# Performance work log

Hardware: AMD Instinct MI355X
Metric: run time of the kernel (lower is better)

## Reference

```python
import math
import jax
import jax.numpy as jnp
from jax import lax
import numpy as np

D_MODEL = 1024
BATCH = 2
SEQ = 8192
DEPTH = 2

HEAD_DIM = 64
ROPE_THETA = 10000.0
NORM_EPS = 1e-6
PLE_DIM = 256
BLOCK = 128

A_HEADS = 8
IDX_HEADS = 8
IDX_DIM = 64
TOPK_MAX = 256

B_HEADS = 8
B_KV_HEADS = 2
B_WINDOW = 128

C_HEADS = 8
C_PATTERNS = ((128, 1), (512, 4), (2048, 16))

D_HEADS = 4
D_QK_DIM = 64
D_V_DIM = 128

A_WIDTH = A_HEADS * HEAD_DIM
B_WIDTH = B_HEADS * HEAD_DIM
C_WIDTH = C_HEADS * HEAD_DIM
D_WIDTH = D_HEADS * D_V_DIM

EVEN_SPLITS = (A_WIDTH, HEAD_DIM, HEAD_DIM, IDX_HEADS * IDX_DIM, IDX_DIM, IDX_HEADS, A_WIDTH,
               B_WIDTH, B_KV_HEADS * HEAD_DIM, B_KV_HEADS * HEAD_DIM, B_WIDTH)
ODD_SPLITS = (C_WIDTH, C_WIDTH, C_WIDTH, C_WIDTH,
              D_HEADS * 2 * D_QK_DIM, D_HEADS * 2 * D_QK_DIM, D_WIDTH, D_WIDTH)


def _rms_norm(x, gain):
    xf = x.astype(jnp.float32)
    y = xf * lax.rsqrt(jnp.mean(xf * xf, axis=-1, keepdims=True) + NORM_EPS)
    return (y * gain.astype(jnp.float32)).astype(x.dtype)


def _rope(x, pos):
    half = x.shape[-1] // 2
    inv = ROPE_THETA ** (-jnp.arange(half, dtype=jnp.float32) / half)
    ang = pos.astype(jnp.float32)[:, None] * inv[None, :]
    cos = jnp.cos(ang)[None, :, None, :]
    sin = jnp.sin(ang)[None, :, None, :]
    xf = x.astype(jnp.float32)
    x1, x2 = xf[..., :half], xf[..., half:]
    return jnp.concatenate([x1 * cos - x2 * sin, x2 * cos + x1 * sin], axis=-1).astype(x.dtype)


def _split(h, sizes):
    offs = np.cumsum(sizes)[:-1].tolist()
    return jnp.split(h, offs, axis=-1)


def _to_blocks(x):
    b, s = x.shape[:2]
    x = x.reshape((b, s // BLOCK, BLOCK) + x.shape[2:])
    return jnp.moveaxis(x, 1, 0)


def _from_blocks(x):
    x = jnp.moveaxis(x, 0, 1)
    return x.reshape((x.shape[0], x.shape[1] * x.shape[2]) + x.shape[3:])


def _dsa_attention(q, k, v, q_idx, k_idx, w_idx):
    bsz, seq = q.shape[:2]
    top_k = min(TOPK_MAX, seq // 4)
    key_pos = jnp.arange(seq)
    bidx = jnp.arange(bsz)[:, None, None]
    scale = HEAD_DIM ** -0.5
    idx_scale = (IDX_HEADS * IDX_DIM) ** -0.5

    def block(args):
        qb, qib, wib, start = args
        t = start + jnp.arange(BLOCK)
        causal = key_pos[None, :] <= t[:, None]
        rel = jax.nn.relu(jnp.einsum('bqhd,bsd->bqhs', qib, k_idx,
                                     preferred_element_type=jnp.float32))
        score = jnp.einsum('bqhs,bqh->bqs', rel, wib.astype(jnp.float32)) * idx_scale
        score = jnp.where(causal[None], score, -jnp.inf)
        _, sel = lax.top_k(score, top_k)
        valid = sel <= t[None, :, None]
        kg = k[bidx, sel]
        vg = v[bidx, sel]
        s = jnp.einsum('bqhd,bqkd->bqhk', qb, kg, preferred_element_type=jnp.float32) * scale
        s = jnp.where(valid[:, :, None, :], s, -jnp.inf)
        pr = jax.nn.softmax(s, axis=-1).astype(v.dtype)
        return jnp.einsum('bqhk,bqkd->bqhd', pr, vg)

    starts = jnp.arange(seq // BLOCK) * BLOCK
    out = lax.map(block, (_to_blocks(q), _to_blocks(q_idx), _to_blocks(w_idx), starts))
    return _from_blocks(out)


def _sliding_window_sink_attention(q, k, v, sinks):
    bsz, seq = q.shape[:2]
    nb = seq // BLOCK
    grp = B_HEADS // B_KV_HEADS
    scale = HEAD_DIM ** -0.5
    qb = q.reshape(bsz, nb, BLOCK, B_KV_HEADS, grp, HEAD_DIM)

    def band(x):
        xb = x.reshape(bsz, nb, BLOCK, B_KV_HEADS, HEAD_DIM)
        prev = jnp.pad(xb, ((0, 0), (1, 0), (0, 0), (0, 0), (0, 0)))[:, :-1]
        return jnp.concatenate([prev, xb], axis=2)

    kb, vb = band(k), band(v)
    s = jnp.einsum('bnqkgd,bnskd->bnkgqs', qb, kb, preferred_element_type=jnp.float32) * scale
    qi = jnp.arange(BLOCK)[:, None]
    kj = jnp.arange(2 * BLOCK)[None, :]
    dist = qi + BLOCK - kj
    in_win = (dist >= 0) & (dist < B_WINDOW)
    mask = in_win[None] & ((jnp.arange(nb)[:, None, None] > 0) | (kj[None] >= BLOCK))
    s = jnp.where(mask[None, :, None, None], s, -jnp.inf)
    sink = sinks.astype(jnp.float32).reshape(1, 1, B_KV_HEADS, grp, 1, 1)
    m = jnp.maximum(jnp.max(s, axis=-1, keepdims=True), sink)
    e = jnp.exp(s - m)
    denom = jnp.sum(e, axis=-1, keepdims=True) + jnp.exp(sink - m)
    pr = (e / denom).astype(v.dtype)
    o = jnp.einsum('bnkgqs,bnskd->bnqkgd', pr, vb)
    return o.reshape(bsz, seq, B_HEADS, HEAD_DIM)


def _dilated_attention(q, k, v):
    seq = q.shape[1]
    scale = HEAD_DIM ** -0.5

    def block(args):
        qb, start = args
        t = start + jnp.arange(BLOCK)
        lses, outs = [], []
        for window, dilation in C_PATTERNS:
            n_keys = window // dilation + 1
            idx = t[:, None] - dilation * jnp.arange(n_keys)[None, :]
            valid = idx >= 0
            idx = jnp.maximum(idx, 0)
            kg = k[:, idx]
            vg = v[:, idx]
            s = jnp.einsum('bqhd,bqnhd->bqhn', qb, kg, preferred_element_type=jnp.float32) * scale
            s = jnp.where(valid[None, :, None, :], s, -jnp.inf)
            m = jnp.max(s, axis=-1, keepdims=True)
            e = jnp.exp(s - m)
            den = jnp.sum(e, axis=-1, keepdims=True)
            o = jnp.einsum('bqhn,bqnhd->bqhd', e.astype(v.dtype), vg,
                           preferred_element_type=jnp.float32) / den
            lses.append(m[..., 0] + jnp.log(den[..., 0]))
            outs.append(o)
        wts = jax.nn.softmax(jnp.stack(lses, axis=0), axis=0)
        comb = jnp.sum(wts[..., None] * jnp.stack(outs, axis=0), axis=0)
        return comb.astype(q.dtype)

    starts = jnp.arange(seq // BLOCK) * BLOCK
    return _from_blocks(lax.map(block, (_to_blocks(q), starts)))


def _diff_attention(q, k, v, lam, sub_gain, lambda_init):
    seq = q.shape[1]
    key_pos = jnp.arange(seq)
    scale = D_QK_DIM ** -0.5

    def block(args):
        qb, start = args
        t = start + jnp.arange(BLOCK)
        s = jnp.einsum('bqhcd,bshcd->bhcqs', qb, k, preferred_element_type=jnp.float32) * scale
        causal = key_pos[None, :] <= t[:, None]
        s = jnp.where(causal, s, -jnp.inf)
        pr = jax.nn.softmax(s, axis=-1)
        a = pr[:, :, 0] - lam * pr[:, :, 1]
        return jnp.einsum('bhqs,bshd->bqhd', a.astype(v.dtype), v)

    starts = jnp.arange(seq // BLOCK) * BLOCK
    o = _from_blocks(lax.map(block, (_to_blocks(q), starts)))
    return _rms_norm(o, sub_gain) * (1.0 - lambda_init)


def _even_layer(h, pos, w_in, w_out, a_q_gain, a_k_gain, idx_k_gain, b_q_gain, b_k_gain, b_sinks):
    bsz, seq, _ = h.shape
    aq, ak, av, iq, ik, iw, ag, bq, bk, bv, bg = _split(h @ w_in, EVEN_SPLITS)
    aq = _rope(_rms_norm(aq.reshape(bsz, seq, A_HEADS, HEAD_DIM), a_q_gain), pos)
    ak = _rope(_rms_norm(ak.reshape(bsz, seq, 1, HEAD_DIM), a_k_gain), pos)[:, :, 0]
    iq = _rope(iq.reshape(bsz, seq, IDX_HEADS, IDX_DIM), pos)
    ik = _rope(_rms_norm(ik.reshape(bsz, seq, 1, IDX_DIM), idx_k_gain), pos)[:, :, 0]
    oa = _dsa_attention(aq, ak, av, iq, ik, iw)
    bq = _rope(_rms_norm(bq.reshape(bsz, seq, B_HEADS, HEAD_DIM), b_q_gain), pos)
    bk = _rope(_rms_norm(bk.reshape(bsz, seq, B_KV_HEADS, HEAD_DIM), b_k_gain), pos)
    bv = bv.reshape(bsz, seq, B_KV_HEADS, HEAD_DIM)
    ob = _sliding_window_sink_attention(bq, bk, bv, b_sinks)
    ya = oa.reshape(bsz, seq, A_WIDTH) * jax.nn.silu(ag)
    yb = ob.reshape(bsz, seq, B_WIDTH) * jax.nn.silu(bg)
    return jnp.concatenate([ya, yb], axis=-1) @ w_out


def _odd_layer(h, pos, w_in, w_out, c_q_gain, c_k_gain, d_q_gain, d_k_gain,
               lq1, lk1, lq2, lk2, sub_gain, lambda_init):
    bsz, seq, _ = h.shape
    cq, ck, cv, cg, dq, dk, dv, dg = _split(h @ w_in, ODD_SPLITS)
    cq = _rope(_rms_norm(cq.reshape(bsz, seq, C_HEADS, HEAD_DIM), c_q_gain), pos)
    ck = _rope(_rms_norm(ck.reshape(bsz, seq, C_HEADS, HEAD_DIM), c_k_gain), pos)
    cv = cv.reshape(bsz, seq, C_HEADS, HEAD_DIM)
    oc = _dilated_attention(cq, ck, cv)
    dq = _rms_norm(dq.reshape(bsz, seq, 2 * D_HEADS, D_QK_DIM), d_q_gain)
    dk = _rms_norm(dk.reshape(bsz, seq, 2 * D_HEADS, D_QK_DIM), d_k_gain)
    dq = _rope(dq, pos).reshape(bsz, seq, D_HEADS, 2, D_QK_DIM)
    dk = _rope(dk, pos).reshape(bsz, seq, D_HEADS, 2, D_QK_DIM)
    dv = dv.reshape(bsz, seq, D_HEADS, D_V_DIM)
    f32 = jnp.float32
    lam = (jnp.exp(jnp.sum(lq1.astype(f32) * lk1.astype(f32)))
           - jnp.exp(jnp.sum(lq2.astype(f32) * lk2.astype(f32))) + lambda_init)
    od = _diff_attention(dq, dk, dv, lam, sub_gain, lambda_init)
    yc = oc.reshape(bsz, seq, C_WIDTH) * jax.nn.silu(cg)
    yd = od.reshape(bsz, seq, D_WIDTH) * jax.nn.silu(dg)
    return jnp.concatenate([yc, yd], axis=-1) @ w_out


def setup_inputs(seed: int = 0) -> dict:
    key = jax.random.key(seed)
    ks = jax.random.split(key, 25)
    n_even = (DEPTH + 1) // 2
    n_odd = DEPTH // 2

    def nrm(k, shape, scale):
        return jax.random.normal(k, shape, jnp.float32) * scale

    def gain(k, shape):
        return 1.0 + 0.02 * jax.random.normal(k, shape, jnp.float32)

    even_out = A_WIDTH + B_WIDTH
    odd_out = C_WIDTH + D_WIDTH
    return {
        'x': nrm(ks[0], (BATCH, SEQ, D_MODEL), 1.0),
        'p': nrm(ks[1], (DEPTH, BATCH, SEQ, PLE_DIM), 1.0),
        'norm_gain': gain(ks[2], (DEPTH, D_MODEL)),
        'w_in_even': nrm(ks[3], (n_even, D_MODEL, sum(EVEN_SPLITS)), D_MODEL ** -0.5),
        'w_out_even': nrm(ks[4], (n_even, even_out, D_MODEL), even_out ** -0.5),
        'a_q_gain': gain(ks[5], (n_even, HEAD_DIM)),
        'a_k_gain': gain(ks[6], (n_even, HEAD_DIM)),
        'idx_k_gain': gain(ks[7], (n_even, IDX_DIM)),
        'b_q_gain': gain(ks[8], (n_even, HEAD_DIM)),
        'b_k_gain': gain(ks[9], (n_even, HEAD_DIM)),
        'b_sinks': nrm(ks[10], (n_even, B_HEADS), 0.5),
        'w_in_odd': nrm(ks[11], (n_odd, D_MODEL, sum(ODD_SPLITS)), D_MODEL ** -0.5),
        'w_out_odd': nrm(ks[12], (n_odd, odd_out, D_MODEL), odd_out ** -0.5),
        'c_q_gain': gain(ks[13], (n_odd, HEAD_DIM)),
        'c_k_gain': gain(ks[14], (n_odd, HEAD_DIM)),
        'd_q_gain': gain(ks[15], (n_odd, D_QK_DIM)),
        'd_k_gain': gain(ks[16], (n_odd, D_QK_DIM)),
        'd_lambda_q1': nrm(ks[17], (n_odd, D_QK_DIM), 0.1),
        'd_lambda_k1': nrm(ks[18], (n_odd, D_QK_DIM), 0.1),
        'd_lambda_q2': nrm(ks[19], (n_odd, D_QK_DIM), 0.1),
        'd_lambda_k2': nrm(ks[20], (n_odd, D_QK_DIM), 0.1),
        'd_subln_gain': gain(ks[21], (n_odd, D_V_DIM)),
        'ple_norm_gain': gain(ks[22], (DEPTH, D_MODEL)),
        'w_ple_gate': nrm(ks[23], (DEPTH, D_MODEL, D_MODEL), D_MODEL ** -0.5),
        'w_ple_proj': nrm(ks[24], (DEPTH, PLE_DIM, D_MODEL), PLE_DIM ** -0.5),
    }


def reference(x, p, norm_gain, w_in_even, w_out_even, a_q_gain, a_k_gain, idx_k_gain,
# ... rest of the reference not shown
```

## Files before the change

kernel.hip:

```cpp
#include <hip/hip_runtime.h>
#include <hip/hip_cooperative_groups.h>
#include <cstdio>
#include <cmath>
namespace cg = cooperative_groups;

#ifndef REP_GEMM
#define REP_GEMM 1
#endif
#ifndef REP_SELA
#define REP_SELA 1
#endif
#ifndef REP_D
#define REP_D 1
#endif
#ifndef REP_C
#define REP_C 1
#endif
#ifndef REP_AATT
#define REP_AATT 1
#endif
#ifndef EN_A
#define EN_A 1
#endif
#ifndef EN_B
// ... 14 lines not shown
typedef unsigned u32x4 __attribute__((ext_vector_type(4)));
typedef unsigned u32x2 __attribute__((ext_vector_type(2)));
typedef float f32x2_t __attribute__((ext_vector_type(2)));
typedef __bf16 bf16x2_t __attribute__((ext_vector_type(2)));
#define LAS __attribute__((address_space(3)))
#define DI __device__ __forceinline__

constexpr int SEQ = 8192, NTOK = 16384, DM = 1024;
constexpr int NPE = 3072, NPO = 4096;
constexpr float EPS = 1e-6f;
constexpr float LOG2E = 1.4426950408889634f;
constexpr int NTHREADS = 512;
constexpr int LDS_BYTES = 150 * 1024;

constexpr size_t MiB = 1u << 20;
constexpr size_t WS_PE = 0;
constexpr size_t WS_ACT = 128 * MiB;
constexpr size_t WS_Y = 160 * MiB;
constexpr size_t WS_WINE = 192 * MiB;
constexpr size_t WS_WOUTE = 198 * MiB;
constexpr size_t WS_WINO = 200 * MiB;
constexpr size_t WS_WOUTO = 208 * MiB;
constexpr size_t WS_WG0 = 210 * MiB;
constexpr size_t WS_WG1 = 212 * MiB;
constexpr size_t WS_WP0 = 214 * MiB;
constexpr size_t WS_WP1 = 215 * MiB;
constexpr size_t WS_ROPE = 216 * MiB;
constexpr size_t WS_SEL = 218 * MiB;
constexpr size_t WS_IW = 226 * MiB;
constexpr size_t WS_SS = 227 * MiB;
constexpr size_t WS_LAM = 228 * MiB;
constexpr size_t WS_BAR = 250 * MiB;
constexpr size_t WS_PBF = 232 * MiB;
constexpr size_t WS_IKS = 229 * MiB;

struct Params {
  const float* in[25];
  float* out;
  unsigned char* ws;
  float inv_freq[32];
};
enum { I_X = 0, I_P, I_NORM_GAIN, I_W_IN_EVEN, I_W_OUT_EVEN, I_A_Q_GAIN, I_A_K_GAIN, I_IDX_K_GAIN, I_B_Q_GAIN, I_B_K_GAIN, I_B_SINKS,
       I_W_IN_ODD, I_W_OUT_ODD, I_C_Q_GAIN, I_C_K_GAIN, I_D_Q_GAIN, I_D_K_GAIN, I_LQ1, I_LK1, I_LQ2, I_LK2, I_SUB_GAIN, I_PLE_NORM_GAIN,
       I_W_PLE_GATE, I_W_PLE_PROJ };

DI unsigned cvtpk(float lo, float hi) { f32x2_t v = {lo, hi}; bf16x2_t b = __builtin_convertvector(v, bf16x2_t); return __builtin_bit_cast(unsigned, b); }
DI float bf2f(bf16 b) { return __uint_as_float(((unsigned)b) << 16); }
DI float fexp2(float x) { return __builtin_amdgcn_exp2f(x); }
DI f32x16 mfma32(bf16x8 a, bf16x8 b, f32x16 c) { return __builtin_amdgcn_mfma_f32_32x32x16_bf16(a, b, c, 0, 0, 0); }
DI f32x4 mfma16(bf16x8 a, bf16x8 b, f32x4 c) { return __builtin_amdgcn_mfma_f32_16x16x32_bf16(a, b, c, 0, 0, 0); }
DI int crow(int i, int h) { return (i & 3) + 8 * (i >> 2) + 4 * h; }
DI s16x4 trread(const bf16* p) { return __builtin_bit_cast(s16x4, __builtin_amdgcn_ds_read_tr16_b64_v4i16((LAS s16x4*)p)); }
DI int opaque_tid() { int t = threadIdx.x; asm volatile("" : "+v"(t)); return t; }
DI void lds_fence() { asm volatile("s_waitcnt lgkmcnt(0)" ::: "memory"); __builtin_amdgcn_wave_barrier(); }

__host__ __device__ __forceinline__ int phys_col(int n) { return (n & ~255) + 128 * ((n >> 5) & 1) + 32 * ((n >> 6) & 3) + (n & 31); }
DI int map_even(int n) { return n < 1216 ? n : (n < 1224 ? 3008 + (n - 1216) : n - 8); }
DI void transpose_tile(const float* W, int K, int N, bf16* WT, int mapmode, int tile, float* scr) {
  const int tid = opaque_tid();
  const int ntn = (N + 63) >> 6, kt = tile / ntn, nt = tile % ntn, k0 = kt * 64, n0 = nt * 64;
#pragma unroll
  for (int i = 0; i < 8; ++i) {
    const int kk = (tid >> 6) + 8 * i, nn = tid & 63, n = n0 + nn;
    scr[kk * 65 + nn] = (n < N) ? W[(size_t)(k0 + kk) * N + n] : 0.f;
  }
  __syncthreads();
  {
    const int nn = tid >> 3, kc = tid & 7, n = n0 + nn;
    if (n < N) {
      const int dst = mapmode == 1 ? phys_col(map_even(n)) : (mapmode == 2 ? phys_col(n) : n);
      const float* s = scr + (kc * 8) * 65 + nn;
      u32x4 o; o.x = cvtpk(s[0], s[65]); o.y = cvtpk(s[2 * 65], s[3 * 65]); o.z = cvtpk(s[4 * 65], s[5 * 65]); o.w = cvtpk(s[6 * 65], s[7 * 65]);
      *(u32x4*)(WT + (size_t)dst * K + k0 + kc * 8) = o;
    }
  }
  __syncthreads();
}

DI float wave_sum(float v) {
#pragma unroll
  for (int o = 1; o < 64; o <<= 1) v += __shfl_xor(v, o);
  return v;
}

DI void phase_prologue(const Params& p, char* lds) {
  const int tid = opaque_tid(), lane = tid & 63, wid = tid >> 6;
  const int nb = gridDim.x, bid = blockIdx.x;
  unsigned char* ws = p.ws;
  float* scr = (float*)lds;
  const int T0 = 16 * 48, T1 = 256, T2 = 16 * 64, T3 = 256, T4 = 256, T5 = 256, T6 = 64, T7 = 64;
  const int NT = T0 + T1 + T2 + T3 + T4 + T5 + T6 + T7;
  for (int it = bid; it < NT; it += nb) {
    int r = it;
    if (r < T0) { transpose_tile(p.in[I_W_IN_EVEN], 1024, 3016, (bf16*)(ws + WS_WINE), 1, r, scr); continue; } r -= T0;
    if (r < T1) { transpose_tile(p.in[I_W_OUT_EVEN], 1024, 1024, (bf16*)(ws + WS_WOUTE), 0, r, scr); continue; } r -= T1;
    if (r < T2) { transpose_tile(p.in[I_W_IN_ODD], 1024, 4096, (bf16*)(ws + WS_WINO), 2, r, scr); continue; } r -= T2;
    if (r < T3) { transpose_tile(p.in[I_W_OUT_ODD], 1024, 1024, (bf16*)(ws + WS_WOUTO), 0, r, scr); continue; } r -= T3;
    if (r < T4) { transpose_tile(p.in[I_W_PLE_GATE], 1024, 1024, (bf16*)(ws + WS_WG0), 0, r, scr); continue; } r -= T4;
    if (r < T5) { transpose_tile(p.in[I_W_PLE_GATE] + 1024 * 1024, 1024, 1024, (bf16*)(ws + WS_WG1), 0, r, scr); continue; } r -= T5;
    if (r < T6) { transpose_tile(p.in[I_W_PLE_PROJ], 256, 1024, (bf16*)(ws + WS_WP0), 0, r, scr); continue; } r -= T6;
    transpose_tile(p.in[I_W_PLE_PROJ] + 256 * 1024, 256, 1024, (bf16*)(ws + WS_WP1), 0, r, scr);
  }
  const int gt = bid * NTHREADS + tid, ngt = nb * NTHREADS;
  { unsigned* z = (unsigned*)(ws + WS_WINE); for (int i = gt; i < 56 * 512; i += ngt) z[(size_t)phys_col(3016 + (i >> 9)) * 512 + (i & 511)] = 0u; }
  { const f32x4* src = (const f32x4*)p.in[I_P]; u32x2* dst = (u32x2*)(ws + WS_PBF); for (int i = gt; i < 2 * NTOK * 256 / 4; i += ngt) { const f32x4 v = src[i]; u32x2 w; w.x = cvtpk(v.x, v.y); w.y = cvtpk(v.z, v.w); dst[i] = w; } }
  { float* ss = (float*)(ws + WS_SS); for (int i = gt; i < 3 * NTOK; i += ngt) ss[i] = 0.f; }
// ... 379 lines not shown

template <int DVB, bool MASKED = true>
DI void attn_step32(const bf16* Kt, int KP, const bf16* Vt, int VP, const bf16x8 (&qf)[4], f32x16 (&o)[DVB], float& m, float& l, unsigned vmask, float c2, int lane) {
  const int r32 = lane & 31, h = lane >> 5;
  f32x16 s;
#pragma unroll
  for (int i = 0; i < 16; ++i) s[i] = 0.f;
#pragma unroll
  for (int t = 0; t < 4; ++t) { const bf16x8 kf = *(const bf16x8*)(Kt + r32 * KP + t * 16 + h * 8); s = mfma32(kf, qf[t], s); }
  float mx = -INFINITY;
#pragma unroll
  for (int i = 0; i < 16; ++i) { if (MASKED) { s[i] = ((vmask >> i) & 1u) ? s[i] : -INFINITY; } mx = fmaxf(mx, s[i]); }
  mx = fmaxf(mx, __shfl_xor(mx, 32));
  const float mn = fmaxf(m, mx * c2);
  if (__any(mn > m)) {
    const float alpha = fexp2(m - mn); l *= alpha;
#pragma unroll
    for (int d = 0; d < DVB; ++d)
#pragma unroll
      for (int i = 0; i < 16; ++i) o[d][i] *= alpha;
    m = mn;
  }
  float ps = 0.f; const float negm = -m;
#pragma unroll
  for (int i = 0; i < 16; ++i) { const float pv = fexp2(__builtin_fmaf(s[i], c2, negm)); s[i] = pv; ps += pv; }
  l += ps;
  bf16x8 pf[2];
  { u32x4 a, b; a.x = cvtpk(s[0], s[1]); a.y = cvtpk(s[2], s[3]); a.z = cvtpk(s[4], s[5]); a.w = cvtpk(s[6], s[7]);
    b.x = cvtpk(s[8], s[9]); b.y = cvtpk(s[10], s[11]); b.z = cvtpk(s[12], s[13]); b.w = cvtpk(s[14], s[15]);
    pf[0] = __builtin_bit_cast(bf16x8, a); pf[1] = __builtin_bit_cast(bf16x8, b); }
  const int i16 = lane & 15, q = i16 >> 2, pp = i16 & 3, blk = (lane >> 4) & 1;
#pragma unroll
  for (int d = 0; d < DVB; ++d)
#pragma unroll
    for (int sk = 0; sk < 2; ++sk) {
      const s16x4 lo = trread(Vt + (16 * sk + 4 * h + q) * VP + 32 * d + 16 * blk + 4 * pp);
      const s16x4 hi = trread(Vt + (16 * sk + 8 + 4 * h + q) * VP + 32 * d + 16 * blk + 4 * pp);
      const bf16x8 vf = __builtin_shufflevector(lo, hi, 0, 1, 2, 3, 4, 5, 6, 7);
      o[d] = mfma32(vf, pf[sk], o[d]);
    }
}

DI unsigned row_range_mask(int lo, int hi) {
  lo = lo < 0 ? 0 : lo; hi = hi > 31 ? 31 : hi;
  if (hi < lo) return 0u;
  const unsigned upto_hi = (hi >= 31) ? 0xffffffffu : ((1u << (hi + 1)) - 1u);
  return upto_hi & ~((1u << lo) - 1u);
}
DI unsigned lane_rows(unsigned m32, int h) {
  const unsigned t = m32 >> (4 * h);
  return (t & 0xFu) | ((t >> 4) & 0xF0u) | ((t >> 8) & 0xF00u) | ((t >> 12) & 0xF000u);
}
constexpr int WP = 72;
constexpr int WAVE_LDS = 2 * 32 * WP * 2;

struct KVRegs { u32x4 k[4], v[4]; };
DI void kv_store(const KVRegs& R, bf16* Ks, bf16* Vs, int lane) {
#pragma unroll
  for (int i = 0; i < 4; ++i) { const int row = (lane >> 3) + 8 * i, ch = lane & 7; *(u32x4*)(Ks + row * WP + ch * 8) = R.k[i]; *(u32x4*)(Vs + row * WP + ch * 8) = R.v[i]; }
}

DI void band_load(KVRegs& R, const bf16* Kg, const bf16* Vg, int NP, int kstart, int dil, int roff, int lane) {
#pragma unroll
  for (int i = 0; i < 4; ++i) {
    const int row = (lane >> 3) + 8 * i, ch = lane & 7; int k = kstart + row; if (k < 0) k = 0;
    const size_t off = (size_t)(dil * k + roff) * NP + ch * 8;
    R.k[i] = *(const u32x4*)(Kg + off); R.v[i] = *(const u32x4*)(Vg + off);
  }
}
template <int DVB>
DI void band_run(const bf16* Kg, const bf16* Vg, int NP, int kbase, int nsteps, int dil, int roff, int qidx, int win,
                 const bf16x8 (&qf)[4], f32x16 (&o)[DVB], float& m, float& l, float c2, bf16* Ks, bf16* Vs, int lane) {
  const int h = lane >> 5;
  KVRegs R; band_load(R, Kg, Vg, NP, kbase, dil, roff, lane);
  for (int j = 0; j < nsteps; ++j) {
    lds_fence();
    kv_store(R, Ks, Vs, lane);
    lds_fence();
    if (j + 1 < nsteps) band_load(R, Kg, Vg, NP, kbase + 32 * (j + 1), dil, roff, lane);
    const int kb = kbase + 32 * j, lo_r = (qidx - win > 0 ? qidx - win : 0) - kb;
    const unsigned vm = lane_rows(row_range_mask(lo_r, qidx - kb), h);
    attn_step32<DVB>(Ks, WP, Vs, WP, qf, o, m, l, vm, c2, lane);
  }
}

DI void write_o64(const f32x16 (&o)[2], float linv, const bf16* gate_row, bf16* y_row, int h) {
#pragma unroll
  for (int d = 0; d < 2; ++d)
#pragma unroll
    for (int g = 0; g < 4; ++g) {
      const int dd = 32 * d + 8 * g + 4 * h;
      const u32x2 gv = *(const u32x2*)(gate_row + dd);
      const float g0 = __uint_as_float(gv.x << 16), g1 = __uint_as_float(gv.x & 0xffff0000u), g2 = __uint_as_float(gv.y << 16), g3 = __uint_as_float(gv.y & 0xffff0000u);
      u32x2 w; w.x = cvtpk(o[d][4 * g] * linv * g0, o[d][4 * g + 1] * linv * g1); w.y = cvtpk(o[d][4 * g + 2] * linv * g2, o[d][4 * g + 3] * linv * g3);
      *(u32x2*)(y_row + dd) = w;
    }
}

DI void load_q(bf16x8 (&qf)[4], const bf16* qrow, int h) {
#pragma unroll
  for (int t = 0; t < 4; ++t) qf[t] = *(const bf16x8*)(qrow + t * 16 + h * 8);
}
template <int DVB> DI void zero_o(f32x16 (&o)[DVB]) {
#pragma unroll
  for (int d = 0; d < DVB; ++d)
#pragma unroll
    for (int i = 0; i < 16; ++i) o[d][i] = 0.f;
}

DI void mixerB_tile(const Params& p, int item, bf16* Ks, bf16* Vs, int lane) {
  const bf16* PE = (const bf16*)(p.ws + WS_PE); bf16* Y = (bf16*)(p.ws + WS_Y);
  const int qblk = item & 255, head = (item >> 8) & 7, b = item >> 11;
  const int r32 = lane & 31, h = lane >> 5, q0 = qblk * 32, kvh = head >> 2;
  const size_t rowb = (size_t)b * SEQ;
  bf16x8 qf[4]; load_q(qf, PE + (rowb + q0 + r32) * NPE + E_BQ + head * 64, h);
  f32x16 o[2]; zero_o<2>(o);
  const float sink2 = p.in[I_B_SINKS][head] * LOG2E;
  float m = sink2, l = (h == 0) ? 1.f : 0.f;
  band_run<2>(PE + rowb * NPE + E_BK + kvh * 64, PE + rowb * NPE + E_BV + kvh * 64, NPE, q0 - 128, 5, 1, 0, q0 + r32, 127, qf, o, m, l, 0.125f * LOG2E, Ks, Vs, lane);
  l += __shfl_xor(l, 32);
  const size_t tok = rowb + q0 + r32;
  write_o64(o, 1.f / l, PE + tok * NPE + E_BG + head * 64, Y + tok * DM + 512 + head * 64, h);
}

DI void mixerC_tile(const Params& p, int item, bf16* Ks, bf16* Vs, int lane) {
  const bf16* PO = (const bf16*)(p.ws + WS_PE); bf16* Y = (bf16*)(p.ws + WS_Y);
  const int qt = item & 15, r16 = (item >> 4) & 15, head = (item >> 8) & 7, b = item >> 11;
  const int r32 = lane & 31, h = lane >> 5, qi0 = qt * 32;
  const size_t rowb = (size_t)b * SEQ;
  const int t = 16 * (qi0 + r32) + r16;
  bf16x8 qf[4]; load_q(qf, PO + (rowb + t) * NPO + O_CQ + head * 64, h);
  f32x16 o[2]; zero_o<2>(o);
  float m = -1e30f, l = 0.f;
  const bf16* Kg = PO + rowb * NPO + O_CK + head * 64; const bf16* Vg = PO + rowb * NPO + O_CV + head * 64;
  const float c2 = 0.125f * LOG2E;
  band_run<2>(Kg, Vg, NPO, qi0 - 128, 5, 16, r16, qi0 + r32, 128, qf, o, m, l, c2, Ks, Vs, lane);
  band_run<2>(Kg, Vg, NPO, 4 * qi0 + (r16 >> 2) - 128, 8, 4, r16 & 3, 4 * (qi0 + r32) + (r16 >> 2), 128, qf, o, m, l, c2, Ks, Vs, lane);
  band_run<2>(Kg, Vg, NPO, 16 * qi0 + r16 - 128, 20, 1, 0, t, 128, qf, o, m, l, c2, Ks, Vs, lane);
  l += __shfl_xor(l, 32);
  const size_t tok = rowb + t;
  write_o64(o, 1.f / l, PO + tok * NPO + O_CG + head * 64, Y + tok * DM + head * 64, h);
}

DI void mixerA_item(const Params& p, int item, bf16* Ks, bf16* Vs, int lane) {
  const bf16* PE = (const bf16*)(p.ws + WS_PE); bf16* Y = (bf16*)(p.ws + WS_Y);
  const unsigned short* SEL = (const unsigned short*)(p.ws + WS_SEL) + (size_t)item * 256;
  const int t = item & (SEQ - 1), b = item >> 13;
  const int r32 = lane & 31, h = lane >> 5, head = r32 & 7;
  const size_t rowb = (size_t)b * SEQ;
  const int count = (t + 1 < 256) ? t + 1 : 256, nsteps = (count + 31) >> 5;
  bf16x8 qf[4]; load_q(qf, PE + (size_t)item * NPE + E_AQ + head * 64, h);
  f32x16 o[2]; zero_o<2>(o);
  float m = -1e30f, l = 0.f;
  const bf16* Kg = PE + rowb * NPE + E_AK; const bf16* Vg = PE + rowb * NPE + E_AV;
  KVRegs R;
#define A_LOAD(j) do { _Pragma("unroll") for (int i = 0; i < 4; ++i) { const int row = (lane >> 3) + 8 * i, ch = lane & 7, e = 32 * (j) + row; \
      const int tokk = (e < count) ? (int)SEL[e] : 0; const size_t off = (size_t)tokk * NPE + ch * 8; R.k[i] = *(const u32x4*)(Kg + off); R.v[i] = *(const u32x4*)(Vg + off); } } while (0)
  A_LOAD(0);
  for (int j = 0; j < nsteps; ++j) {
    lds_fence();
    kv_store(R, Ks, Vs, lane);
    lds_fence();
    if (j + 1 < nsteps) A_LOAD(j + 1);
    const unsigned vm = lane_rows(row_range_mask(0, count - 1 - 32 * j), h);
    attn_step32<2>(Ks, WP, Vs, WP, qf, o, m, l, vm, 0.125f * LOG2E, lane);
  }
#undef A_LOAD
  l += __shfl_xor(l, 32);
  if (r32 < 8) write_o64(o, 1.f / l, PE + (size_t)item * NPE + E_AG + head * 64, Y + (size_t)item * DM + head * 64, h);
}

DI unsigned f2ord(float f) { f += 0.f; const unsigned u = __float_as_uint(f); return (u & 0x80000000u) ? ~u : (u | 0x80000000u); }
DI int block_excl_scan(int v, int* tmp, int* tot) {
  const int lane = threadIdx.x & 63, wid = threadIdx.x >> 6;
  int inc = v;
#pragma unroll
  for (int o = 1; o < 64; o <<= 1) { const int u = __shfl_up(inc, o); if (lane >= o) inc += u; }
  if (lane == 63) tmp[wid] = inc;
  __syncthreads();
  int base = 0, total = 0;
#pragma unroll
  for (int w = 0; w < 8; ++w) { const int x = tmp[w]; if (w < wid) base += x; total += x; }
  *tot = total;
  return base + inc - v;
}

DI float dpp_sum8(float v) {
  v += __builtin_bit_cast(float, __builtin_amdgcn_mov_dpp(__builtin_bit_cast(int, v), 0xB1, 0xF, 0xF, true));
  v += __builtin_bit_cast(float, __builtin_amdgcn_mov_dpp(__builtin_bit_cast(int, v), 0x4E, 0xF, 0xF, true));
  v += __builtin_bit_cast(float, __builtin_amdgcn_mov_dpp(__builtin_bit_cast(int, v), 0x141, 0xF, 0xF, true));
  return v;
}
DI void hist_find(const int* hist, int* misc, int need, int& digit, int& nneed, int& cnt) {
  const int tid = threadIdx.x;
  typedef int i32x4 __attribute__((ext_vector_type(4)));
  const i32x4 h0 = *(const i32x4*)(hist + tid * 8), h1 = *(const i32x4*)(hist + tid * 8 + 4);
  int hh[8] = {h0.x, h0.y, h0.z, h0.w, h1.x, h1.y, h1.z, h1.w}; int tot = 0;
#pragma unroll
  for (int k = 0; k < 8; ++k) tot += hh[k];
  int total; const int ex = block_excl_scan(tot, misc, &total);
  int above = total - ex - tot;
#pragma unroll
  for (int k = 7; k >= 0; --k) { const int c = hh[k]; if (above < need && above + c >= need) { misc[16] = tid * 8 + k; misc[17] = need - above; misc[18] = c; } above += c; }
  __syncthreads();
  digit = misc[16]; nneed = misc[17]; cnt = misc[18];
  __syncthreads();
}
DI unsigned long long mkcmp(float v, int idx) { return ((unsigned long long)f2ord(v) << 16) | ((unsigned long long)(8191 - idx) << 3); }
DI float ord2f(unsigned k) { return __uint_as_float((k & 0x80000000u) ? (k ^ 0x80000000u) : ~k); }
DI float half_sum(float v) { auto rr = __builtin_amdgcn_permlane32_swap(__float_as_uint(v), __float_as_uint(v), false, false); return __uint_as_float(rr[0]) + __uint_as_float(rr[1]); }
// ... 15 lines not shown
    unsigned long long T = 0ull;
    if (cnt != need) {
      if (cnt <= CL_CAP) {
#pragma unroll
        for (int i = 0; i < 16; ++i) { const int idx = tid + 512 * i; if (idx < n && bin[i] == bstar) { const int slot = atomicAdd(&misc[20], 1); clist[slot] = mkcmp(val[i], idx); } }
        __syncthreads();
        if (tid < cnt) { const unsigned long long c = clist[tid]; int rank = 0; for (int jx = 0; jx < cnt; ++jx) rank += (clist[jx] > c) ? 1 : 0;
          if (rank == need - 1) { misc[21] = (int)(unsigned)(c & 0xffffffffull); misc[22] = (int)(unsigned)(c >> 32); } }
        __syncthreads();
        T = ((unsigned long long)(unsigned)misc[22] << 32) | (unsigned long long)(unsigned)misc[21];
      } else {
        unsigned long long prefix = 0ull; int shift = 36;
        for (int pass = 0; pass < 4; ++pass) {
          for (int i = tid; i < 4096; i += 512) hist[i] = 0;
          __syncthreads();
#pragma unroll
          for (int i = 0; i < 16; ++i) { const int idx = tid + 512 * i; if (idx < n && bin[i] == bstar) { const unsigned long long c = mkcmp(val[i], idx); if (pass == 0 || (c >> (shift + 12)) == prefix) atomicAdd(&hist[(int)((c >> shift) & 4095ull)], 1); } }
          __syncthreads();
          int digit, nneed, c2;
          hist_find(hist, misc, need, digit, nneed, c2);
          prefix = (prefix << 12) | (unsigned long long)digit; need = nneed;
          if (c2 == need) break;
          shift -= 12;
        }
        T = prefix << shift;
      }
    }
    int mycnt = 0; unsigned selm = 0;
#pragma unroll
    for (int i = 0; i < 16; ++i) { const int idx = tid + 512 * i;
      bool sel = false;
      if (idx < n) { if (bin[i] > bstar) sel = true; else if (bin[i] == bstar) sel = (mkcmp(val[i], idx) >= T); }
      if (sel) { ++mycnt; selm |= (1u << i); } }
    int total; int pos = block_excl_scan(mycnt, misc + 8, &total);
#pragma unroll
    for (int i = 0; i < 16; ++i) { if ((selm >> i) & 1u) { if (pos < 256) out[pos] = (unsigned short)(tid + 512 * i); ++pos; } }
    __syncthreads();
}

DI void selectA_item(const Params& p, int item, char* lds) {
  const bf16* PE = (const bf16*)(p.ws + WS_PE);
  const float* IW = (const float*)(p.ws + WS_IW);
  unsigned short* SEL = (unsigned short*)(p.ws + WS_SEL);
  float* sc = (float*)lds;
  int* hist = (int*)(lds + 4 * 8192 * 4);
  int* misc = hist + 4096;
  unsigned* mm = (unsigned*)(misc + 24);
  unsigned long long* clist = (unsigned long long*)(misc + 96);
  const int tid = opaque_tid(), lane = tid & 63, wid = tid >> 6, r32 = lane & 31, h = lane >> 5;
  const int b = item >> 11, t0 = (item & 2047) * 4;
  const size_t rowb = (size_t)b * SEQ;
  const int nk = t0 + 4, ntile = (nk + 31) >> 5;
  if (tid < 4) { mm[tid * 2] = 0xFFFFFFFFu; mm[tid * 2 + 1] = 0u; }
  __syncthreads();
  bf16x8 qf[4]; load_q(qf, PE + (rowb + t0 + (r32 >> 3)) * NPE + E_IQ + (r32 & 7) * 64, h);
  float wq[16];
#pragma unroll
  for (int i = 0; i < 16; ++i) wq[i] = IW[(rowb + t0 + (i >> 2)) * 8 + (i & 3) + 4 * h] * 0.04419417382415922f;
  const bf16* Kt = (const bf16*)(p.ws + WS_IKS) + (size_t)b * 256 * 2048 + lane * 8;
  {
    bf16x8 kf[4], kn[4];
#pragma unroll
    for (int t = 0; t < 4; ++t) { kf[t] = (bf16x8){0, 0, 0, 0, 0, 0, 0, 0}; kn[t] = kf[t]; }
    if (wid < ntile) {
#pragma unroll
      for (int t = 0; t < 4; ++t) kf[t] = *(const bf16x8*)(Kt + (size_t)wid * 2048 + t * 512);
    }
    float lo0 = INFINITY, hi0 = -INFINITY, lo1 = INFINITY, hi1 = -INFINITY;
    for (int kt = wid; kt < ntile; kt += 8) {
      if (kt + 8 < ntile) {
#pragma unroll
        for (int t = 0; t < 4; ++t) kn[t] = *(const bf16x8*)(Kt + (size_t)(kt + 8) * 2048 + t * 512);
      }
      f32x16 s;
#pragma unroll
      for (int i = 0; i < 16; ++i) s[i] = 0.f;
#pragma unroll
      for (int t = 0; t < 4; ++t) s = mfma32(qf[t], kf[t], s);
      float v[4];
#pragma unroll
      for (int q = 0; q < 4; ++q) {
        float a = wq[4 * q] * fmaxf(s[4 * q], 0.f);
#pragma unroll
        for (int jj = 1; jj < 4; ++jj) a += wq[4 * q + jj] * fmaxf(s[4 * q + jj], 0.f);
        v[q] = half_sum(a) + 0.f;
      }
      const float va = h ? v[2] : v[0], vb = h ? v[3] : v[1];
      const int key = kt * 32 + r32;
      sc[(2 * h) * 8192 + key] = va; sc[(2 * h + 1) * 8192 + key] = vb;
      lo0 = fminf(lo0, va); hi0 = fmaxf(hi0, va); lo1 = fminf(lo1, vb); hi1 = fmaxf(hi1, vb);
#pragma unroll
      for (int t = 0; t < 4; ++t) kf[t] = kn[t];
    }
    if (wid < ntile) {
#pragma unroll
      for (int o = 1; o < 32; o <<= 1) { lo0 = fminf(lo0, __shfl_xor(lo0, o)); hi0 = fmaxf(hi0, __shfl_xor(hi0, o)); lo1 = fminf(lo1, __shfl_xor(lo1, o)); hi1 = fmaxf(hi1, __shfl_xor(hi1, o)); }
      if (r32 == 0) { atomicMin(&mm[(2 * h) * 2], f2ord(lo0)); atomicMax(&mm[(2 * h) * 2 + 1], f2ord(hi0)); atomicMin(&mm[(2 * h + 1) * 2], f2ord(lo1)); atomicMax(&mm[(2 * h + 1) * 2 + 1], f2ord(hi1)); }
    }
  }
  __syncthreads();
  {
    const int g = wid >> 1, gt = tid & 127, upper = wid & 1;
    const int t = t0 + g, n = t + 1;
    const bool big = n > 256;
    const float* scq = sc + g * 8192;
    unsigned short* out = SEL + (rowb + t) * 256;
    int* histq = hist + g * 1024;
    unsigned long long* clq = clist + g * 128;
    int* mq = misc + 32 + g * 8;
    const float lo = ord2f(mm[g * 2]), hi = ord2f(mm[g * 2 + 1]);
    const float scale = (hi > lo) ? 1023.f / (hi - lo) : 0.f;
    for (int i = gt; i < 1024; i += 128) histq[i] = 0;
    if (gt == 0) { mq[0] = 0; mq[6] = 0; }
    __syncthreads();
    float uu[64];
#pragma unroll
    for (int i = 0; i < 64; ++i) { const int idx = gt + 128 * i; const float v = (idx < n) ? scq[idx] : lo; const float u = (v - lo) * scale; uu[i] = u;
      if (big && idx < n) { int bb = (int)u; bb = bb > 1023 ? 1023 : bb; atomicAdd(&histq[bb], 1); } }
    __syncthreads();
    typedef int i32x4 __attribute__((ext_vector_type(4)));
    const i32x4 h0 = *(const i32x4*)(histq + gt * 8), h1 = *(const i32x4*)(histq + gt * 8 + 4);
    const int hh[8] = {h0.x, h0.y, h0.z, h0.w, h1.x, h1.y, h1.z, h1.w};
    int tot = 0;
#pragma unroll
    for (int k = 0; k < 8; ++k) tot += hh[k];
    int inc = tot;
#pragma unroll
    for (int o = 1; o < 64; o <<= 1) { const int ux = __shfl_down(inc, o); if (lane + o < 64) inc += ux; }
    if (lane == 0) misc[wid] = inc;
    __syncthreads();
    {
      int above = inc - tot + (upper ? 0 : misc[wid + 1]);
      if (big) {
#pragma unroll
        for (int k = 7; k >= 0; --k) { const int c = hh[k]; if (above < 256 && above + c >= 256) { mq[1] = gt * 8 + k; mq[2] = 256 - above; mq[3] = c; } above += c; }
      }
    }
    __syncthreads();
    const int bstar = mq[1], need = mq[2], cnt = mq[3];
    const float flo = (float)bstar, fhi = (bstar >= 1023) ? INFINITY : (float)(bstar + 1);
    const bool tie = big && cnt != need;
    if (tie) {
      if (cnt <= 128) {
#pragma unroll
        for (int i = 0; i < 64; ++i) { const int idx = gt + 128 * i; if (idx < n && uu[i] >= flo && uu[i] < fhi) { const int slot = atomicAdd(&mq[0], 1); clq[slot] = mkcmp(scq[idx], idx); } }
      } else if (gt == 0) mq[6] = 1;
    }
    __syncthreads();
    if (tie && cnt <= 128 && gt < cnt) { const unsigned long long c = clq[gt]; int rank = 0; for (int jx = 0; jx < cnt; ++jx) rank += (clq[jx] > c) ? 1 : 0;
      if (rank == need - 1) { mq[4] = (int)(unsigned)(c & 0xffffffffull); mq[5] = (int)(unsigned)(c >> 32); } }
    __syncthreads();
    const unsigned long long T = tie ? (((unsigned long long)(unsigned)mq[5] << 32) | (unsigned long long)(unsigned)mq[4]) : 0ull;
    const bool fast = big && !(tie && cnt > 128);
    unsigned long long selm = 0ull;
    if (fast) {
#pragma unroll
      for (int i = 0; i < 64; ++i) { const int idx = gt + 128 * i;
        if (idx < n) { const float u = uu[i]; bool sel = u >= fhi; if (!sel && u >= flo) sel = !tie || (mkcmp(scq[idx], idx) >= T); if (sel) selm |= (1ull << i); } }
    }
    const int mycnt = __popcll(selm);
    int pinc = mycnt;
#pragma unroll
    for (int o = 1; o < 64; o <<= 1) { const int ux = __shfl_up(pinc, o); if (lane >= o) pinc += ux; }
    if (lane == 63) misc[8 + wid] = pinc;
    __syncthreads();
    if (fast) {
      int pos = pinc - mycnt + (upper ? misc[8 + wid - 1] : 0);
      while (selm) { const int i = __ffsll((long long)selm) - 1; selm &= selm - 1ull; if (pos < 256) out[pos] = (unsigned short)(gt + 128 * i); ++pos; }
    } else if (!big) {
      for (int i = gt; i < n; i += 128) out[i] = (unsigned short)i;
    }
    __syncthreads();
  }
  for (int q = 0; q < 4; ++q) {
    if (misc[32 + q * 8 + 6]) { const int t = t0 + q; select_slow(sc + q * 8192, t + 1, SEL + (rowb + t) * 256, ord2f(mm[q * 2]), ord2f(mm[q * 2 + 1]), hist, misc, clist); }
  }
  __syncthreads();
}

constexpr int DKP = 72, DVP = 136;
constexpr int D_STAGE = (64 * DKP * 2 + 64 * DVP) * 2;
DI void mixerD_unit(const Params& p, int b, int head, int qb, char* lds) {
  const bf16* PO = (const bf16*)(p.ws + WS_PE); bf16* Y = (bf16*)(p.ws + WS_Y);
  const int tid = opaque_tid(), lane = tid & 63, wid = tid >> 6, r32 = lane & 31, h = lane >> 5;
  const int map = wid & 1, qsub = wid >> 1;
  const size_t rowb = (size_t)b * SEQ;
  const int qpos = 128 * qb + 32 * qsub + r32;
  bf16x8 qf[4]; load_q(qf, PO + (rowb + qpos) * NPO + O_DQ + (2 * head + map) * 64, h);
  f32x16 o[4]; zero_o<4>(o);
  float m = -1e30f, l = 0.f;
  const int nsteps = 2 * qb + 2;
  const bf16* K1g = PO + rowb * NPO + O_DK + (2 * head) * 64;
  const bf16* K2g = K1g + 64;
  const bf16* Vg = PO + rowb * NPO + O_DV + head * 128;
  u32x4 rk1, rk2, rv[2];
#define D_LOAD(j) do { const int row = tid >> 3, ch = tid & 7; const size_t off = (size_t)((j) * 64 + row) * NPO + ch * 8; rk1 = *(const u32x4*)(K1g + off); rk2 = *(const u32x4*)(K2g + off); \
    _Pragma("unroll") for (int i = 0; i < 2; ++i) { const int c = tid + 512 * i, vr = c >> 4, vc = c & 15; rv[i] = *(const u32x4*)(Vg + (size_t)((j) * 64 + vr) * NPO + vc * 8); } } while (0)
  __syncthreads();
  D_LOAD(0);
  for (int j = 0; j < nsteps; ++j) {
    char* st = lds + (j & 1) * D_STAGE;
    bf16* K1s = (bf16*)st; bf16* K2s = K1s + 64 * DKP; bf16* Vs = K2s + 64 * DKP;
    { const int row = tid >> 3, ch = tid & 7; *(u32x4*)(K1s + row * DKP + ch * 8) = rk1; *(u32x4*)(K2s + row * DKP + ch * 8) = rk2;
#pragma unroll
      for (int i = 0; i < 2; ++i) { const int c = tid + 512 * i, vr = c >> 4, vc = c & 15; *(u32x4*)(Vs + vr * DVP + vc * 8) = rv[i]; } }
    __syncthreads();
    if (j + 1 < nsteps) D_LOAD(j + 1);
    const bf16* Ks = map ? K2s : K1s;
#pragma unroll
    for (int sub = 0; sub < 2; ++sub) {
      const int k0 = j * 64 + sub * 32;
      if (k0 <= 128 * qb + 32 * qsub + 31) {
        if (k0 + 31 <= 128 * qb + 32 * qsub) {
          attn_step32<4, false>(Ks + sub * 32 * DKP, DKP, Vs + sub * 32 * DVP, DVP, qf, o, m, l, 0xffffu, 0.125f * LOG2E, lane);
        } else {
          unsigned vm = 0;
#pragma unroll
          for (int i = 0; i < 16; ++i) if (k0 + crow(i, h) <= qpos) vm |= (1u << i);
          attn_step32<4, true>(Ks + sub * 32 * DKP, DKP, Vs + sub * 32 * DVP, DVP, qf, o, m, l, vm, 0.125f * LOG2E, lane);
        }
      }
    }
  }
#undef D_LOAD
  l += __shfl_xor(l, 32);
  const float linv = 1.f / l;
  __syncthreads();
  float* xch = (float*)lds + qsub * 4096;
  if (map == 1) {
#pragma unroll
// ... 65 lines not shown
        if (sum == G) break;
        __builtin_amdgcn_s_sleep(1);
        if ((++sp & 255u) == 0u) { if (xb_ld(&bar[XB_TMO])) break; if (sp > XB_SPIN_CAP) { atomicAdd(&bar[XB_TMO], 1u); break; } }
    }
    nloc = mine > 0u ? mine : 1u; nx = cnt > 0u ? cnt : 1u;
}

__device__ __forceinline__ void xcd_barrier(const XcdBarrier& b) {
    asm volatile("s_waitcnt vmcnt(0)" ::: "memory");
    __syncthreads();
    if (threadIdx.x == 0) {
        unsigned* bar = b.bar;
        __builtin_amdgcn_s_waitcnt(0);
        unsigned nloc = b.st[0], nx = b.st[1];
        if (nloc == 0u) { xcd_barrier_complete(bar, b.x, nloc, nx); b.st[0] = nloc; b.st[1] = nx; }
        const unsigned old = xb_add(&bar[XB_XSUB(b.x)], 1u);
        const unsigned gen = old / nloc;
        if (old + 1u == (gen + 1u) * nloc) {
            __builtin_amdgcn_fence(__ATOMIC_RELEASE, "agent");
            asm volatile("s_waitcnt vmcnt(0)" ::: "memory");
            const unsigned og = xb_add(&bar[XB_TOP], 1u);
            const unsigned tg = og / nx;
            if (og + 1u == (tg + 1u) * nx) xb_add(&bar[XB_TOPGEN], 1u);
            else XB_SPIN(xb_ld(&bar[XB_TOPGEN]) == tg, bar);
            __builtin_amdgcn_fence(__ATOMIC_ACQUIRE, "agent");
            xb_add(&bar[XB_XGEN(b.x)], 1u);
            asm volatile("s_waitcnt vmcnt(0)" ::: "memory");
        } else {
            XB_SPIN(xb_ld(&bar[XB_XGEN(b.x)]) == gen, bar);
            __builtin_amdgcn_fence(__ATOMIC_ACQUIRE, "agent");
            asm volatile("s_waitcnt vmcnt(0)" ::: "memory");
        }
    }
    __syncthreads();
}


__global__ void __launch_bounds__(NTHREADS) fwd_kernel(Params p) {
  extern __shared__ __attribute__((aligned(16))) char smem[];
  cg::grid_group grid = cg::this_grid();
  char* lds = smem;
  volatile LAS unsigned* xb_st = (volatile LAS unsigned*)((LAS char*)smem + (LDS_BYTES - 16));
  if (threadIdx.x < 2) xb_st[threadIdx.x] = 0u;
  __syncthreads();
  const XcdBarrier xbar = xcd_barrier_post((unsigned*)(p.ws + WS_BAR), xb_st);
#define FRESH_IDS const int tid = opaque_tid(), lane = tid & 63, wid = tid >> 6; const int gw = blockIdx.x * 8 + wid, ngw = gridDim.x * 8; bf16* Ks = (bf16*)(lds + wid * WAVE_LDS); bf16* Vs = Ks + 32 * WP; (void)gw; (void)ngw; (void)Ks; (void)Vs; (void)lane;

  phase_prologue(p, lds);
  if (p.ws == nullptr) grid.sync();
  xcd_barrier(xbar);
  for (int rep = 0; rep < REP_GEMM; ++rep) phase_inproj(p, 0, lds);
  xcd_barrier(xbar);
#if EN_A
  for (int rep = 0; rep < REP_SELA; ++rep) for (int it = blockIdx.x; it < 2 * 2048; it += gridDim.x) selectA_item(p, it, lds);
  xcd_barrier(xbar);
  { FRESH_IDS for (int rep = 0; rep < REP_AATT; ++rep) for (int it = gw; it < NTOK; it += ngw) mixerA_item(p, it, Ks, Vs, lane); }
#else
  { unsigned* y = (unsigned*)(p.ws + WS_Y); for (int i = blockIdx.x * NTHREADS + (int)threadIdx.x; i < NTOK * 256; i += gridDim.x * NTHREADS) { const int row = i >> 8, c = i & 255; y[row * 512 + c] = 0u; } }
#endif
#if EN_B
  { FRESH_IDS for (int it = gw; it < 4096; it += ngw) mixerB_tile(p, it, Ks, Vs, lane); }
#else
  { unsigned* y = (unsigned*)(p.ws + WS_Y); for (int i = blockIdx.x * NTHREADS + (int)threadIdx.x; i < NTOK * 256; i += gridDim.x * NTHREADS) { const int row = i >> 8, c = i & 255; y[row * 512 + 256 + c] = 0u; } }
#endif
  xcd_barrier(xbar);
  phase_outproj(p, 0, lds);
  xcd_barrier(xbar);
  phase_ple(p, 0, lds);
  xcd_barrier(xbar);
  phase_inproj(p, 1, lds);
  xcd_barrier(xbar);
#if EN_D
  for (int rep = 0; rep < REP_D; ++rep) {
#pragma unroll 1
    for (int u2 = blockIdx.x * 2; u2 < 512; u2 += gridDim.x * 2) {
#pragma unroll 1
      for (int k = 0; k < 2; ++k) { const int u = u2 >> 1, bh = u >> 5, pr = u & 31; mixerD_unit(p, bh >> 2, bh & 3, k ? 63 - pr : pr, lds); }
    }
  }
#else
  { unsigned* y = (unsigned*)(p.ws + WS_Y); for (int i = blockIdx.x * NTHREADS + (int)threadIdx.x; i < NTOK * 256; i += gridDim.x * NTHREADS) { const int row = i >> 8, c = i & 255; y[row * 512 + 256 + c] = 0u; } }
#endif
#if EN_C
  __syncthreads();
  { FRESH_IDS for (int rep = 0; rep < REP_C; ++rep) for (int it = gw; it < 4096; it += ngw) mixerC_tile(p, it, Ks, Vs, lane); }
#else
  { unsigned* y = (unsigned*)(p.ws + WS_Y); for (int i = blockIdx.x * NTHREADS + (int)threadIdx.x; i < NTOK * 256; i += gridDim.x * NTHREADS) { const int row = i >> 8, c = i & 255; y[row * 512 + c] = 0u; } }
#endif
  xcd_barrier(xbar);
  phase_outproj(p, 1, lds);
  xcd_barrier(xbar);
  phase_ple(p, 1, lds);
}

extern "C" void kernel_launch(void* const* d_in, const int* in_sizes, int n_in, void* d_out, int out_size, void* d_ws, size_t ws_size, hipStream_t stream) {
  static int grid_blocks = 0;
  if (!grid_blocks) {
    int dev = 0, cus = 0, per_cu = 0;
    hipGetDevice(&dev);
    hipDeviceGetAttribute(&cus, hipDeviceAttributeMultiprocessorCount, dev);
    hipFuncSetAttribute((const void*)fwd_kernel, hipFuncAttributeMaxDynamicSharedMemorySize, LDS_BYTES);
    hipOccupancyMaxActiveBlocksPerMultiprocessor(&per_cu, (const void*)fwd_kernel, NTHREADS, LDS_BYTES);
    if (per_cu < 1) per_cu = 1;
    grid_blocks = cus * per_cu;
    if (grid_blocks > 256) grid_blocks = 256;
  }
  Params p{};
// ... 9 lines not shown
```

Baseline: 1.678 ms.

## Stage top-k indices in LDS, lighten select barriers, serpentine work assignment

```diff
diff --git a/kernel.hip b/kernel.hip
--- a/kernel.hip
+++ b/kernel.hip
@@ -90,6 +90,7 @@
 DI int crow(int i, int h) { return (i & 3) + 8 * (i >> 2) + 4 * h; }
 DI s16x4 trread(const bf16* p) { return __builtin_bit_cast(s16x4, __builtin_amdgcn_ds_read_tr16_b64_v4i16((LAS s16x4*)p)); }
 DI int opaque_tid() { int t = threadIdx.x; asm volatile("" : "+v"(t)); return t; }
+DI void lds_barrier() { asm volatile("s_waitcnt lgkmcnt(0)" ::: "memory"); __builtin_amdgcn_s_barrier(); asm volatile("" ::: "memory"); }
 DI void lds_fence() { asm volatile("s_waitcnt lgkmcnt(0)" ::: "memory"); __builtin_amdgcn_wave_barrier(); }
 
 __host__ __device__ __forceinline__ int phys_col(int n) { return (n & ~255) + 128 * ((n >> 5) & 1) + 32 * ((n >> 6) & 3) + (n & 31); }
@@ -575,7 +576,7 @@
   return (t & 0xFu) | ((t >> 4) & 0xF0u) | ((t >> 8) & 0xF00u) | ((t >> 12) & 0xF000u);
 }
 constexpr int WP = 72;
-constexpr int WAVE_LDS = 2 * 32 * WP * 2;
+constexpr int WAVE_LDS = 2 * 32 * WP * 2 + 512;
 
 struct KVRegs { u32x4 k[4], v[4]; };
 DI void kv_store(const KVRegs& R, bf16* Ks, bf16* Vs, int lane) {
@@ -677,8 +678,12 @@
   float m = -1e30f, l = 0.f;
   const bf16* Kg = PE + rowb * NPE + E_AK; const bf16* Vg = PE + rowb * NPE + E_AV;
   KVRegs R;
+  unsigned short* sel_l = (unsigned short*)(Vs + 32 * WP);
+  lds_fence();
+  *(u32x2*)(sel_l + 4 * lane) = *(const u32x2*)(SEL + 4 * lane);
+  lds_fence();
 #define A_LOAD(j) do { _Pragma("unroll") for (int i = 0; i < 4; ++i) { const int row = (lane >> 3) + 8 * i, ch = lane & 7, e = 32 * (j) + row; \
-      const int tokk = (e < count) ? (int)SEL[e] : 0; const size_t off = (size_t)tokk * NPE + ch * 8; R.k[i] = *(const u32x4*)(Kg + off); R.v[i] = *(const u32x4*)(Vg + off); } } while (0)
+      const int tokk = (e < count) ? (int)sel_l[e] : 0; const size_t off = (size_t)tokk * NPE + ch * 8; R.k[i] = *(const u32x4*)(Kg + off); R.v[i] = *(const u32x4*)(Vg + off); } } while (0)
   A_LOAD(0);
   for (int j = 0; j < nsteps; ++j) {
     lds_fence();
@@ -800,7 +805,7 @@
   const size_t rowb = (size_t)b * SEQ;
   const int nk = t0 + 4, ntile = (nk + 31) >> 5;
   if (tid < 4) { mm[tid * 2] = 0xFFFFFFFFu; mm[tid * 2 + 1] = 0u; }
-  __syncthreads();
+  lds_barrier();
   bf16x8 qf[4]; load_q(qf, PE + (rowb + t0 + (r32 >> 3)) * NPE + E_IQ + (r32 & 7) * 64, h);
   float wq[16];
 #pragma unroll
@@ -846,7 +851,7 @@
       if (r32 == 0) { atomicMin(&mm[(2 * h) * 2], f2ord(lo0)); atomicMax(&mm[(2 * h) * 2 + 1], f2ord(hi0)); atomicMin(&mm[(2 * h + 1) * 2], f2ord(lo1)); atomicMax(&mm[(2 * h + 1) * 2 + 1], f2ord(hi1)); }
     }
   }
-  __syncthreads();
+  lds_barrier();
   {
     const int g = wid >> 1, gt = tid & 127, upper = wid & 1;
     const int t = t0 + g, n = t + 1;
@@ -860,12 +865,12 @@
     const float scale = (hi > lo) ? 1023.f / (hi - lo) : 0.f;
     for (int i = gt; i < 1024; i += 128) histq[i] = 0;
     if (gt == 0) { mq[0] = 0; mq[6] = 0; }
-    __syncthreads();
+    lds_barrier();
     float uu[64];
 #pragma unroll
     for (int i = 0; i < 64; ++i) { const int idx = gt + 128 * i; const float v = (idx < n) ? scq[idx] : lo; const float u = (v - lo) * scale; uu[i] = u;
       if (big && idx < n) { int bb = (int)u; bb = bb > 1023 ? 1023 : bb; atomicAdd(&histq[bb], 1); } }
-    __syncthreads();
+    lds_barrier();
     typedef int i32x4 __attribute__((ext_vector_type(4)));
     const i32x4 h0 = *(const i32x4*)(histq + gt * 8), h1 = *(const i32x4*)(histq + gt * 8 + 4);
     const int hh[8] = {h0.x, h0.y, h0.z, h0.w, h1.x, h1.y, h1.z, h1.w};
@@ -876,7 +881,7 @@
 #pragma unroll
     for (int o = 1; o < 64; o <<= 1) { const int ux = __shfl_down(inc, o); if (lane + o < 64) inc += ux; }
     if (lane == 0) misc[wid] = inc;
-    __syncthreads();
+    lds_barrier();
     {
       int above = inc - tot + (upper ? 0 : misc[wid + 1]);
       if (big) {
@@ -884,7 +889,7 @@
         for (int k = 7; k >= 0; --k) { const int c = hh[k]; if (above < 256 && above + c >= 256) { mq[1] = gt * 8 + k; mq[2] = 256 - above; mq[3] = c; } above += c; }
       }
     }
-    __syncthreads();
+    lds_barrier();
     const int bstar = mq[1], need = mq[2], cnt = mq[3];
     const float flo = (float)bstar, fhi = (bstar >= 1023) ? INFINITY : (float)(bstar + 1);
     const bool tie = big && cnt != need;
@@ -894,10 +899,10 @@
         for (int i = 0; i < 64; ++i) { const int idx = gt + 128 * i; if (idx < n && uu[i] >= flo && uu[i] < fhi) { const int slot = atomicAdd(&mq[0], 1); clq[slot] = mkcmp(scq[idx], idx); } }
       } else if (gt == 0) mq[6] = 1;
     }
-    __syncthreads();
+    lds_barrier();
     if (tie && cnt <= 128 && gt < cnt) { const unsigned long long c = clq[gt]; int rank = 0; for (int jx = 0; jx < cnt; ++jx) rank += (clq[jx] > c) ? 1 : 0;
       if (rank == need - 1) { mq[4] = (int)(unsigned)(c & 0xffffffffull); mq[5] = (int)(unsigned)(c >> 32); } }
-    __syncthreads();
+    lds_barrier();
     const unsigned long long T = tie ? (((unsigned long long)(unsigned)mq[5] << 32) | (unsigned long long)(unsigned)mq[4]) : 0ull;
     const bool fast = big && !(tie && cnt > 128);
     unsigned long long selm = 0ull;
@@ -911,19 +916,19 @@
 #pragma unroll
     for (int o = 1; o < 64; o <<= 1) { const int ux = __shfl_up(pinc, o); if (lane >= o) pinc += ux; }
     if (lane == 63) misc[8 + wid] = pinc;
-    __syncthreads();
+    lds_barrier();
     if (fast) {
       int pos = pinc - mycnt + (upper ? misc[8 + wid - 1] : 0);
       while (selm) { const int i = __ffsll((long long)selm) - 1; selm &= selm - 1ull; if (pos < 256) out[pos] = (unsigned short)(gt + 128 * i); ++pos; }
     } else if (!big) {
       for (int i = gt; i < n; i += 128) out[i] = (unsigned short)i;
     }
-    __syncthreads();
+    lds_barrier();
   }
   for (int q = 0; q < 4; ++q) {
     if (misc[32 + q * 8 + 6]) { const int t = t0 + q; select_slow(sc + q * 8192, t + 1, SEL + (rowb + t) * 256, ord2f(mm[q * 2]), ord2f(mm[q * 2 + 1]), hist, misc, clist); }
   }
-  __syncthreads();
+  lds_barrier();
 }
 
 constexpr int DKP = 72, DVP = 136;
@@ -1095,7 +1100,7 @@
   for (int rep = 0; rep < REP_GEMM; ++rep) phase_inproj(p, 0, lds);
   xcd_barrier(xbar);
 #if EN_A
-  for (int rep = 0; rep < REP_SELA; ++rep) for (int it = blockIdx.x; it < 2 * 2048; it += gridDim.x) selectA_item(p, it, lds);
+  for (int rep = 0; rep < REP_SELA; ++rep) for (int k = 0; k * (int)gridDim.x < 2 * 2048; ++k) { const int it = k * (int)gridDim.x + ((k & 1) ? (int)gridDim.x - 1 - (int)blockIdx.x : (int)blockIdx.x); if (it < 2 * 2048) selectA_item(p, it, lds); }
   xcd_barrier(xbar);
   { FRESH_IDS for (int rep = 0; rep < REP_AATT; ++rep) for (int it = gw; it < NTOK; it += ngw) mixerA_item(p, it, Ks, Vs, lane); }
 #else
```

Result: faster. 1.629 ms (-2.9%).
